# Kernel optimization log

Measured on AMD Instinct MI355X. Metric: run time of the kernel, lower is better.

## Reference

```python
"""One hybrid decoder layer (macaron FFN pair around a parallel head-group token mixer).

Layer l:
  h = h + 1/2 * SwiGLU_1(RMSNorm(h))
  u = RMSNorm(h) @ W_in_mix      (single combined projection, columns partitioned among head groups)
  y_pool = multi-scale causal pooling mixer (4 channel groups, windows 2/4/8/16)
  y_gla  = chunked gated linear attention (4 heads, low-rank data-dependent decay)
  h = h + concat(y_pool, y_gla) @ W_out_mix
  h = h + 1/2 * SwiGLU_2(RMSNorm(h))
Output = RMSNorm_final(h).

Inputs: x (BATCH, SEQ, D_MODEL) float32 plus per-layer parameters stacked on a leading DEPTH axis.
Output: (BATCH, SEQ, D_MODEL).
"""
import jax, jax.numpy as jnp
from jax import lax

D_MODEL = 2048
BATCH = 4
SEQ = 2048
DEPTH = 1

D_MIX = D_MODEL
D_POOL = D_MIX // 2
POOL_WINDOWS = (2, 4, 8, 16)
N_POOL_GROUPS = len(POOL_WINDOWS)
POOL_GROUP_DIM = D_POOL // N_POOL_GROUPS
D_GLA = D_MIX - D_POOL
GLA_HEADS = 4
GLA_DV = D_GLA // GLA_HEADS
GLA_DK_TOTAL = D_GLA // 2
GLA_DK = GLA_DK_TOTAL // GLA_HEADS
GLA_GATE_RANK = 16
GATE_LOGIT_NORMALIZER = 16.0
CHUNK = 64
D_IN = D_POOL + 2 * GLA_DK_TOTAL + 2 * D_GLA + GLA_GATE_RANK
D_FF = 5632
EPS = 1e-6


def rmsnorm(x, g):
    xf = x.astype(jnp.float32)
    y = xf * lax.rsqrt(jnp.mean(xf * xf, axis=-1, keepdims=True) + EPS)
    return (y * g.astype(jnp.float32)).astype(x.dtype)


def swiglu(h, w_in, w_out):
    gu = h @ w_in
    gate, up = gu[..., :D_FF], gu[..., D_FF:]
    return (jax.nn.silu(gate) * up) @ w_out


def pool_mixer(u, w_pool, pool_scale):
    """u: (B, S, D_POOL). Trailing-window means (cumulative-sum form) minus the token,
    then per-group linear map and per-channel scale."""
    B, S, _ = u.shape
    uf = u.astype(jnp.float32).reshape(B, S, N_POOL_GROUPS, POOL_GROUP_DIM)
    cs = jnp.cumsum(uf, axis=1)
    pos1 = jnp.arange(1, S + 1, dtype=jnp.int32)
    means = []
    for gi, w in enumerate(POOL_WINDOWS):
        c = cs[:, :, gi]
        shifted = jnp.pad(c, ((0, 0), (w, 0), (0, 0)))[:, :S]
        cnt = jnp.minimum(pos1, w).astype(jnp.float32)[None, :, None]
        means.append((c - shifted) / cnt)
    pooled = jnp.stack(means, axis=2) - uf
    y = jnp.einsum('bsgc,gcd->bsgd', pooled.astype(u.dtype), w_pool)
    return y.reshape(B, S, D_POOL) * pool_scale


def gla_mixer(q, k, v, g_out, gate_lr, w_alpha, b_alpha, gla_norm):
    """Chunked gated linear attention. q,k: (B,S,DK_TOTAL); v,g_out: (B,S,D_GLA); gate_lr: (B,S,RANK)."""
    B, S, _ = q.shape
    N = S // CHUNK
    log_alpha = jax.nn.log_sigmoid((gate_lr @ w_alpha + b_alpha).astype(jnp.float32)) / GATE_LOGIT_NORMALIZER

    def heads(t, d):
        return t.astype(jnp.float32).reshape(B, N, CHUNK, GLA_HEADS, d).transpose(0, 3, 1, 2, 4)

    qh = heads(q, GLA_DK) * (GLA_DK ** -0.5)
    kh = heads(k, GLA_DK)
    vh = heads(v, GLA_DV)
    bcum = jnp.cumsum(heads(log_alpha, GLA_DK), axis=3)
    b_last = bcum[:, :, :, -1:]
    q_dec = qh * jnp.exp(bcum)
    k_inv = kh * jnp.exp(-bcum)
    k_tail = kh * jnp.exp(b_last - bcum)

    mask = jnp.tril(jnp.ones((CHUNK, CHUNK), dtype=bool))
    scores = jnp.where(mask, jnp.einsum('bhnid,bhnjd->bhnij', q_dec, k_inv), 0.0)
    o_intra = jnp.einsum('bhnij,bhnjv->bhniv', scores, vh)

    kv_chunk = jnp.einsum('bhncd,bhncv->bhndv', k_tail, vh)
    decay_chunk = jnp.exp(b_last[:, :, :, 0])

    def step(state, inp):
        dec, kv = inp
        return state * dec[..., None] + kv, state

    init = jnp.zeros((B, GLA_HEADS, GLA_DK, GLA_DV), jnp.float32)
    _, states = lax.scan(step, init, (decay_chunk.transpose(2, 0, 1, 3), kv_chunk.transpose(2, 0, 1, 3, 4)))
    states = states.transpose(1, 2, 0, 3, 4)
    o = o_intra + jnp.einsum('bhncd,bhndv->bhncv', q_dec, states)

    o = o * lax.rsqrt(jnp.mean(o * o, axis=-1, keepdims=True) + EPS) * gla_norm.astype(jnp.float32)
    o = o.transpose(0, 2, 3, 1, 4).reshape(B, S, D_GLA)
    return (o * jax.nn.silu(g_out.astype(jnp.float32))).astype(q.dtype)


def setup_inputs(seed: int = 0) -> dict:
    key = jax.random.key(seed)
    ks = jax.random.split(key, 16)
    f32 = jnp.float32

    def nrm(k, shape, fan_in):
        return jax.random.normal(k, shape, f32) * (fan_in ** -0.5)

    def gain(k, shape):
        return 1.0 + 0.02 * jax.random.normal(k, shape, f32)

    L = DEPTH
    return {
        "x": jax.random.normal(ks[0], (BATCH, SEQ, D_MODEL), f32),
        "ffn1_norm": gain(ks[1], (L, D_MODEL)),
        "ffn1_w_in": nrm(ks[2], (L, D_MODEL, 2 * D_FF), D_MODEL),
        "ffn1_w_out": nrm(ks[3], (L, D_FF, D_MODEL), D_FF),
        "mix_norm": gain(ks[4], (L, D_MODEL)),
        "w_in_mix": nrm(ks[5], (L, D_MODEL, D_IN), D_MODEL),
        "w_pool": nrm(ks[6], (L, N_POOL_GROUPS, POOL_GROUP_DIM, POOL_GROUP_DIM), POOL_GROUP_DIM),
        "pool_scale": 1.0 + 0.1 * jax.random.normal(ks[7], (L, D_POOL), f32),
        "w_alpha": nrm(ks[8], (L, GLA_GATE_RANK, GLA_DK_TOTAL), GLA_GATE_RANK),
        "b_alpha": 0.01 * jax.random.normal(ks[9], (L, GLA_DK_TOTAL), f32),
        "gla_norm": gain(ks[10], (L, GLA_DV)),
        "w_out_mix": nrm(ks[11], (L, D_MIX, D_MODEL), D_MIX),
        "ffn2_norm": gain(ks[12], (L, D_MODEL)),
        "ffn2_w_in": nrm(ks[13], (L, D_MODEL, 2 * D_FF), D_MODEL),
        "ffn2_w_out": nrm(ks[14], (L, D_FF, D_MODEL), D_FF),
        "final_norm": gain(ks[15], (D_MODEL,)),
    }


def reference(x, ffn1_norm, ffn1_w_in, ffn1_w_out, mix_norm, w_in_mix, w_pool, pool_scale,
              w_alpha, b_alpha, gla_norm, w_out_mix, ffn2_norm, ffn2_w_in, ffn2_w_out, final_norm):
    h = x
    o_q = D_POOL
    o_k = o_q + GLA_DK_TOTAL
    o_v = o_k + GLA_DK_TOTAL
    o_g = o_v + D_GLA
    o_r = o_g + D_GLA
    for l in range(DEPTH):
        h = h + 0.5 * swiglu(rmsnorm(h, ffn1_norm[l]), ffn1_w_in[l], ffn1_w_out[l])
        u = rmsnorm(h, mix_norm[l]) @ w_in_mix[l]
        y_pool = pool_mixer(u[..., :o_q], w_pool[l], pool_scale[l])
        y_gla = gla_mixer(u[..., o_q:o_k], u[..., o_k:o_v], u[..., o_v:o_g], u[..., o_g:o_r],
                          u[..., o_r:], w_alpha[l], b_alpha[l], gla_norm[l])
        h = h + jnp.concatenate([y_pool.astype(h.dtype), y_gla.astype(h.dtype)], axis=-1) @ w_out_mix[l]
        h = h + 0.5 * swiglu(rmsnorm(h, ffn2_norm[l]), ffn2_w_in[l], ffn2_w_out[l])
    return rmsnorm(h, final_norm)
```

## Files before the change

kernel.hip:

```cpp
#include <hip/hip_runtime.h>
#include <hip/hip_cooperative_groups.h>
#include <cstdio>
#include <cstdint>
namespace cg = cooperative_groups;
namespace pg8 {
#define PG8_LAS __attribute__((address_space(3)))
typedef unsigned short bf16_t;
typedef short bf16x8 __attribute__((ext_vector_type(8)));
typedef float f32x4 __attribute__((ext_vector_type(4)));
typedef unsigned u32x4 __attribute__((ext_vector_type(4)));
constexpr int BM = 256, BK = 64, HALF = 128, HTB = HALF * BK * 2  , STAGE_BYTES = 8 * HTB, NXCD = 8, WGM = 8;

__host__ __device__ __forceinline__ int lds_byte(int r, int c) { const int st = (r >> 4) * 2 + (c >> 5), rr = r & 15, cc = c & 31, ob = rr * 64 + cc * 2; return st * 1024 + (ob ^ (((ob >> 9) & 1) << 5)); }
__host__ __device__ __forceinline__ void stage_rc(int b, int& R, int& C) { const int st = b / 1024, sb = b % 1024, swz = sb ^ (((sb >> 9) & 1) << 5); R = (st >> 1) * 16 + swz / 64; C = (st & 1) * 32 + (swz % 64) / 2; }
__host__ __device__ __forceinline__ int perm32(int rho) { const int n = rho >> 4, i = rho & 15; return 8 * (i >> 2) + 4 * n + (i & 3); }

struct Unit { int pm, pn; };
struct Gemm { const bf16_t* A; const bf16_t* Bt; int M, N, K; };

struct StaticOrder {
    int nM, nN, nwg, G, c;
    __host__ __device__ void init(int M, int N, int G_, int c_) { nM = M / BM; nN = N / BM; nwg = nM * nN; G = G_; c = c_; }
    __host__ __device__ bool next(int i, Unit& u) const {
        const long L = (long)i * G + c; if (L >= nwg) return false;
        int wgid = (int)L; { const int q = nwg / NXCD, r = nwg % NXCD, xcd = wgid % NXCD, off = wgid / NXCD; wgid = (xcd < r ? xcd * (q + 1) : r * (q + 1) + (xcd - r) * q) + off; }
        const int nig = WGM * nN, gid = wgid / nig, fm = gid * WGM, gsz = (nM - fm) < WGM ? (nM - fm) : WGM;
        u.pm = fm + ((wgid % nig) % gsz); u.pn = (wgid % nig) / gsz; return true;
    }
    __device__ __forceinline__ void a_ready(const Unit&) const {}
    __device__ __forceinline__ void done(const Unit&) const {}
};

__device__ __forceinline__ unsigned cvt_pk_bf16(float lo, float hi) { unsigned r; asm volatile("v_cvt_pk_bf16_f32 %0, %1, %2" : "=v"(r) : "v"(lo), "v"(hi)); return r; }
typedef float f32x2 __attribute__((ext_vector_type(2)));
constexpr float RMS_EPS = 1e-6f;
typedef unsigned u32x2 __attribute__((ext_vector_type(2)));
__device__ __forceinline__ float silu_f(float g) { return g * __builtin_amdgcn_rcpf(1.0f + __builtin_amdgcn_exp2f(-1.44269504089f * g)); }

struct EpiSwiGLU {
    static constexpr bool PERM = true, AFTER_DRAIN = false;
    bf16_t* O; int ldc; const float* rowss; float inv_d;
    __device__ __forceinline__ void operator()(const f32x4 (&acc)[2][2][4][2], const Unit& u, int wr, int wc, int fr, int fq) const {
        const int row0 = u.pm * BM + wr * 64 + fr, col0 = u.pn * HALF + wc * 32 + 8 * fq;
#pragma unroll
        for (int ai = 0; ai < 2; ++ai)
#pragma unroll
            for (int m = 0; m < 4; ++m) {
                const int row = row0 + ai * HALF + m * 16;
                const float rs = rsqrtf(rowss[row] * inv_d + RMS_EPS);
                const f32x4 g0 = acc[ai][0][m][0] * rs, g1 = acc[ai][0][m][1] * rs, u0 = acc[ai][1][m][0] * rs, u1 = acc[ai][1][m][1] * rs;
                u32x4 w;
                w.x = cvt_pk_bf16(silu_f(g0[0]) * u0[0], silu_f(g0[1]) * u0[1]); w.y = cvt_pk_bf16(silu_f(g0[2]) * u0[2], silu_f(g0[3]) * u0[3]);
                w.z = cvt_pk_bf16(silu_f(g1[0]) * u1[0], silu_f(g1[1]) * u1[1]); w.w = cvt_pk_bf16(silu_f(g1[2]) * u1[2], silu_f(g1[3]) * u1[3]);
                *(u32x4*)(O + (size_t)row * ldc + col0) = w;
            }
    }
};
// ... 130 lines not shown
            PG8_WAIT_L(8); PG8_BAR; PG8_WAIT_L(0); PG8_MMA(0, 0, At, B0); PG8_BAR; PG8_SCHED;
            PG8_LDB(B1, 1, 1); PG8_STAGE(PG8_SB(1, 0), b3, voffB);
            PG8_BAR; PG8_WAIT_L(0); PG8_MMA(0, 1, At, B1); PG8_BAR;
            PG8_LDA(At, 1, 1); PG8_STAGE(PG8_SA(1, 0), a3, voffA);
            PG8_BAR; PG8_WAIT_L(0); PG8_MMA(1, 0, At, B0); PG8_BAR; PG8_SCHED;
            PG8_STAGE(PG8_SB(1, 1), b3 + hstep, voffB);
            PG8_WAIT_V(6); PG8_BAR; PG8_MMA(1, 1, At, B1); PG8_BAR;
            }
        }
        if constexpr (ALIGN_EPI) { if (wr == 0) PG8_BAR; }
        if constexpr (!Epi::AFTER_DRAIN) { E(acc, cur, wr, wc, fr, fq); S.done(cur); }
        if (!has_next) break;
#pragma unroll
        for (int a = 0; a < 2; ++a)
#pragma unroll
            for (int b = 0; b < 2; ++b)
#pragma unroll
                for (int m = 0; m < 4; ++m)
#pragma unroll
                    for (int n = 0; n < 2; ++n) acc[a][b][m][n] = (f32x4){0.f, 0.f, 0.f, 0.f};
        cur = nxt; cA = nA; cB = nB; ++ui;
        if constexpr (ALIGN_EPI) { if (wr == 1) PG8_BAR; }
    }
    PG8_WAIT_V(0);
    if constexpr (!ALIGN_EPI) { if (wr == 0) PG8_BAR; }
    PG8_BAR;
    if constexpr (Epi::AFTER_DRAIN) { E.fused(acc, cur, wr, wc, fr, fq, lds, wid, lane); S.done(cur); }
#undef PG8_SA
#undef PG8_SB
#undef PG8_STAGE
#undef PG8_LDA
#undef PG8_LDB
#undef PG8_MMA
#undef PG8_WAIT_V
#undef PG8_WAIT_L
#undef PG8_BAR
#undef PG8_SCHED
}
}
using pg8::bf16_t; using pg8::bf16x8; using pg8::f32x4; using pg8::u32x4; using pg8::u32x2; using pg8::cvt_pk_bf16; using pg8::silu_f; using pg8::RMS_EPS;
#define LAS __attribute__((address_space(3)))
#define LDS_WAIT() asm volatile("s_waitcnt lgkmcnt(0)" ::: "memory")

constexpr int DM = 2048, SEQ = 2048, M = 8192, DFF = 5632, DIN = 4112, DU = 4096;
constexpr int OQ = 1024, OKK = 1536, OV = 2048, OG = 3072;
constexpr int NWAVES = 8, NTHR = 512;
constexpr float INV_DM = 1.0f / 2048.0f;

constexpr size_t MiB = 1u << 20;
constexpr size_t WS_ROWSS = 0;
constexpr size_t WS_GL = 256 * 1024;
constexpr size_t WS_DEC = 1 * MiB;
constexpr size_t WS_W1IN = 2 * MiB, WS_W1OUT = 46 * MiB, WS_WMIX = 68 * MiB, WS_WPOOL = 85 * MiB, WS_WOUT = 86 * MiB, WS_W2IN = 94 * MiB, WS_W2OUT = 138 * MiB;
constexpr size_t WS_A = 160 * MiB, WS_ACT = 192 * MiB, WS_U = 192 * MiB, WS_Y = 256 * MiB, WS_KVT = 2 * MiB, WS_END = 288 * MiB;

constexpr int RING_BYTES = 131072, LDS_BYTES = 147456;

__device__ __forceinline__ unsigned f2bf(float f) { unsigned u = __builtin_bit_cast(unsigned, f); return (u + 0x7fffu + ((u >> 16) & 1u)) >> 16; }
__device__ __forceinline__ unsigned pk2(float lo, float hi) { return f2bf(lo) | (f2bf(hi) << 16); }
__device__ __forceinline__ float bf_lo(unsigned v) { return __builtin_bit_cast(float, v << 16); }
__device__ __forceinline__ float bf_hi(unsigned v) { return __builtin_bit_cast(float, v & 0xffff0000u); }
__device__ __forceinline__ float wave_sum(float v) {
#pragma unroll
    for (int o = 1; o < 64; o <<= 1) v += __shfl_xor(v, o);
    return v;
}
#define MFMA16(a, b, c) __builtin_amdgcn_mfma_f32_16x16x32_bf16((a), (b), (c), 0, 0, 0)

__device__ __forceinline__ int swiglu_row(int n) { return n < DFF ? ((n >> 7) * 256 + (n & 127)) : (((n - DFF) >> 7) * 256 + 128 + ((n - DFF) & 127)); }
__device__ __forceinline__ void transpose_item(const float* W, int K, int N, bf16_t* WT, int mode, LAS float* scr, int item, int lane) {
    const int nblk = (N + 31) / 32, kb = item / nblk, nb = item % nblk, k0 = 64 * kb, n0 = 32 * nb;
    const int rsub = lane >> 3, n4 = (lane & 7) * 4; const bool ok = (n0 + n4) < N;
    f32x4 v[8];
#pragma unroll
    for (int i = 0; i < 8; ++i) v[i] = ok ? *(const f32x4*)(W + (size_t)(k0 + 8 * i + rsub) * N + n0 + n4) : (f32x4){0.f, 0.f, 0.f, 0.f};
#pragma unroll
    for (int i = 0; i < 8; ++i) { LAS float* d = scr + (8 * i + rsub) * 33 + n4; d[0] = v[i][0]; d[1] = v[i][1]; d[2] = v[i][2]; d[3] = v[i][3]; }
    LDS_WAIT();
    const int c = lane & 7;
#pragma unroll
    for (int j = 0; j < 4; ++j) { const int n = (lane >> 3) + 8 * j; const LAS float* s = scr + (8 * c) * 33 + n;
        u32x4 o; o.x = pk2(s[0 * 33], s[1 * 33]); o.y = pk2(s[2 * 33], s[3 * 33]); o.z = pk2(s[4 * 33], s[5 * 33]); o.w = pk2(s[6 * 33], s[7 * 33]);
        const int nn = n0 + n;
        if (nn < N) { const int drow = mode == 1 ? swiglu_row(nn) : nn; *(u32x4*)(WT + (size_t)drow * K + k0 + 8 * c) = o; } }
    LDS_WAIT();
}

struct Args { const float* in[16]; float* out; unsigned char* ws; int ph_lo, ph_hi; };

__device__ __forceinline__ void p0_prologue(const Args& a, LAS unsigned char* lds, int gw, int NGW, int lane, int wave) {
    unsigned char* ws = a.ws;
    LAS float* scr = (LAS float*)(lds + wave * 16384);
    constexpr int I_IN = (DM / 64) * (2 * DFF / 32), I_OUT = (DFF / 64) * (DM / 32), I_MIX = (DM / 64) * ((DIN + 31) / 32), I_POOL1 = (256 / 64) * (256 / 32), I_O = (DM / 64) * (DM / 32);
    constexpr int NITEMS = 2 * I_IN + 2 * I_OUT + I_MIX + 4 * I_POOL1 + I_O;
    for (int it = gw; it < NITEMS; it += NGW) {
        int r = it;
        if (r < I_IN) { transpose_item(a.in[2], DM, 2 * DFF, (bf16_t*)(ws + WS_W1IN), 1, scr, r, lane); continue; } r -= I_IN;
        if (r < I_OUT) { transpose_item(a.in[3], DFF, DM, (bf16_t*)(ws + WS_W1OUT), 0, scr, r, lane); continue; } r -= I_OUT;
        if (r < I_MIX) { transpose_item(a.in[5], DM, DIN, (bf16_t*)(ws + WS_WMIX), 0, scr, r, lane); continue; } r -= I_MIX;
        if (r < 4 * I_POOL1) { const int g = r / I_POOL1; transpose_item(a.in[6] + g * 65536, 256, 256, (bf16_t*)(ws + WS_WPOOL) + g * 65536, 0, scr, r % I_POOL1, lane); continue; } r -= 4 * I_POOL1;
        if (r < I_O) { transpose_item(a.in[11], DM, DM, (bf16_t*)(ws + WS_WOUT), 0, scr, r, lane); continue; } r -= I_O;
        if (r < I_IN) { transpose_item(a.in[13], DM, 2 * DFF, (bf16_t*)(ws + WS_W2IN), 1, scr, r, lane); continue; } r -= I_IN;
        transpose_item(a.in[14], DFF, DM, (bf16_t*)(ws + WS_W2OUT), 0, scr, r, lane);
    }
    const float* x = a.in[0]; const float* g1 = a.in[1]; bf16_t* A = (bf16_t*)(ws + WS_A); float* rowss = (float*)(ws + WS_ROWSS);
    for (int m = gw; m < M; m += NGW) {
        const f32x4* xr = (const f32x4*)(x + (size_t)m * DM) + lane; const f32x4* gr = (const f32x4*)g1 + lane;
// ... 25 lines not shown
        __syncthreads();
    }
}

__device__ __forceinline__ void pool_task(int task, const bf16_t* U, const bf16_t* WpT, const float* pool_scale, bf16_t* Y, LAS unsigned char* lds, int tid, int wave, int lane) {
    const int tt = task >> 2, g = task & 3, T0 = 64 * tt, p0 = T0 % SEQ, w = 2 << g;
    const int fr = lane & 15, fq = lane >> 4;
    LAS bf16_t* UL = (LAS bf16_t*)lds;
    LAS bf16_t* PA = (LAS bf16_t*)(lds + 40960);
#pragma unroll
    for (int i = 0; i < 5; ++i) { const int ch = tid + 512 * i, r = ch >> 5, c16 = ch & 31, pos = p0 - 16 + r;
        u32x4 v = {0u, 0u, 0u, 0u};
        if (pos >= 0) v = *(const u32x4*)(U + (size_t)(T0 - 16 + r) * DU + g * 256 + c16 * 8);
        *(LAS u32x4*)(UL + r * 256 + c16 * 8) = v; }
    __syncthreads();
    {
        const int cp = tid & 127, tq = tid >> 7, i0 = 16 * tq;
        const LAS unsigned* UL32 = (const LAS unsigned*)UL; LAS unsigned* PA32 = (LAS unsigned*)PA;
        float s0 = 0.f, s1 = 0.f;
        for (int s = i0 - w + 1; s < i0; ++s) { const unsigned v = UL32[(s + 16) * 128 + cp]; s0 += bf_lo(v); s1 += bf_hi(v); }
        for (int i = i0; i < i0 + 16; ++i) {
            const unsigned v = UL32[(i + 16) * 128 + cp]; const float a0 = bf_lo(v), a1 = bf_hi(v);
            s0 += a0; s1 += a1;
            const int pos = p0 + i; const int cnt = (pos + 1) < w ? (pos + 1) : w; const float inv = 1.0f / (float)cnt;
            PA32[i * 132 + cp] = cvt_pk_bf16(s0 * inv - a0, s1 * inv - a1);
            const unsigned o = UL32[(i - w + 1 + 16) * 128 + cp]; s0 -= bf_lo(o); s1 -= bf_hi(o);
        }
    }
    __syncthreads();
    f32x4 acc[4][2];
#pragma unroll
    for (int mt = 0; mt < 4; ++mt)
#pragma unroll
        for (int nt = 0; nt < 2; ++nt) acc[mt][nt] = (f32x4){0.f, 0.f, 0.f, 0.f};
    const bf16_t* wp = WpT + (size_t)g * 65536 + (size_t)(32 * wave + fr) * 256 + 8 * fq;
#pragma unroll
    for (int ks = 0; ks < 8; ++ks) {
        bf16x8 wf[2];
#pragma unroll
        for (int nt = 0; nt < 2; ++nt) wf[nt] = *(const bf16x8*)(wp + nt * 16 * 256 + 32 * ks);
#pragma unroll
        for (int mt = 0; mt < 4; ++mt) { const bf16x8 af = *(const LAS bf16x8*)(PA + (16 * mt + fr) * 264 + 32 * ks + 8 * fq);
#pragma unroll
            for (int nt = 0; nt < 2; ++nt) acc[mt][nt] = MFMA16(wf[nt], af, acc[mt][nt]); }
    }
#pragma unroll
    for (int nt = 0; nt < 2; ++nt) { const int n = 32 * wave + 16 * nt + 4 * fq; const f32x4 sc = *(const f32x4*)(pool_scale + g * 256 + n);
#pragma unroll
        for (int mt = 0; mt < 4; ++mt) { const f32x4 v = acc[mt][nt] * sc; u32x2 o; o.x = cvt_pk_bf16(v[0], v[1]); o.y = cvt_pk_bf16(v[2], v[3]);
            *(u32x2*)(Y + (size_t)(T0 + 16 * mt + fr) * DM + g * 256 + n) = o; } }
    __syncthreads();
}

__device__ __forceinline__ void gla_bcum(const float* GL, const float* w_alpha, const float* b_alpha, int T0, int h, LAS float* GLs, LAS float* BC, LAS float* SEG, int tid) {
    for (int i = tid; i < 1024; i += NTHR) GLs[i] = GL[(size_t)T0 * 16 + i];
    const int d = tid & 127, q = tid >> 7;
    float wa[16];
#pragma unroll
    for (int r = 0; r < 16; ++r) wa[r] = w_alpha[r * 512 + h * 128 + d];
    const float ba = b_alpha[h * 128 + d];
    __syncthreads();
    float c = 0.f;
#pragma unroll 4
    for (int tt = 0; tt < 16; ++tt) { const int t = 16 * q + tt; float z = ba;
#pragma unroll
        for (int r = 0; r < 16; ++r) z += GLs[t * 16 + r] * wa[r];
        const float ls = fminf(z, 0.f) - log1pf(expf(-fabsf(z)));
        c += ls * 0.0625f; BC[t * 128 + d] = c; }
    SEG[q * 128 + d] = c;
    __syncthreads();
    float off = 0.f;
    for (int qq = 0; qq < q; ++qq) off += SEG[qq * 128 + d];
    if (q > 0) {
#pragma unroll 4
        for (int tt = 0; tt < 16; ++tt) BC[(16 * q + tt) * 128 + d] += off; }
    __syncthreads();
}
__device__ __forceinline__ u32x4 pack8(const unsigned (&b)[8]) { u32x4 o; o.x = b[0] | (b[1] << 16); o.y = b[2] | (b[3] << 16); o.z = b[4] | (b[5] << 16); o.w = b[6] | (b[7] << 16); return o; }
__device__ __forceinline__ void gla_stage_vt(const bf16_t* U, int T0, int h, LAS bf16_t* VT, int tid) {
    const int dvp = tid & 127, cgrp = tid >> 7;
#pragma unroll
    for (int hf = 0; hf < 2; ++hf) { const int c8 = 16 * cgrp + 8 * hf; unsigned a[8], b[8];
#pragma unroll
        for (int cc = 0; cc < 8; ++cc) { const unsigned vv = *(const unsigned*)(U + (size_t)(T0 + c8 + cc) * DU + OV + h * 256 + 2 * dvp); a[cc] = vv & 0xffffu; b[cc] = vv >> 16; }
        *(LAS u32x4*)(VT + (2 * dvp) * 72 + c8) = pack8(a); *(LAS u32x4*)(VT + (2 * dvp + 1) * 72 + c8) = pack8(b); }
}
constexpr int GL_OFF = 0, BC_OFF = 4096, SEG_OFF = 36864;
__device__ __forceinline__ void gla_kv_task(int task, const bf16_t* U, const float* GL, const float* w_alpha, const float* b_alpha, float* KVT, float* DEC, LAS unsigned char* lds, int tid, int wave, int lane) {
    const int b = task >> 7, h = (task >> 5) & 3, n = task & 31, T0 = b * SEQ + n * 64;
    const int fr = lane & 15, fq = lane >> 4;
    LAS float* GLs = (LAS float*)(lds + GL_OFF); LAS float* BC = (LAS float*)(lds + BC_OFF); LAS float* SEG = (LAS float*)(lds + SEG_OFF);
    LAS bf16_t* KT = (LAS bf16_t*)(lds + 38912);
    LAS bf16_t* VT = (LAS bf16_t*)(lds + 57344);
    gla_bcum(GL, w_alpha, b_alpha, T0, h, GLs, BC, SEG, tid);
    { const int dp = tid & 63, cg8 = tid >> 6; const float bl0 = BC[63 * 128 + 2 * dp], bl1 = BC[63 * 128 + 2 * dp + 1]; unsigned k0[8], k1[8];
#pragma unroll
      for (int cc = 0; cc < 8; ++cc) { const int c = 8 * cg8 + cc; const unsigned kv = *(const unsigned*)(U + (size_t)(T0 + c) * DU + OKK + h * 128 + 2 * dp);
          k0[cc] = f2bf(bf_lo(kv) * expf(bl0 - BC[c * 128 + 2 * dp])); k1[cc] = f2bf(bf_hi(kv) * expf(bl1 - BC[c * 128 + 2 * dp + 1])); }
      *(LAS u32x4*)(KT + (2 * dp) * 72 + 8 * cg8) = pack8(k0); *(LAS u32x4*)(KT + (2 * dp + 1) * 72 + 8 * cg8) = pack8(k1); }
    gla_stage_vt(U, T0, h, VT, tid);
    __syncthreads();
    f32x4 acc[2][8];
#pragma unroll
    for (int mt = 0; mt < 2; ++mt)
#pragma unroll
        for (int nt = 0; nt < 8; ++nt) acc[mt][nt] = (f32x4){0.f, 0.f, 0.f, 0.f};
#pragma unroll
    for (int ks = 0; ks < 2; ++ks) { bf16x8 vf[2];
#pragma unroll
        for (int mt = 0; mt < 2; ++mt) vf[mt] = *(const LAS bf16x8*)(VT + (32 * wave + 16 * mt + fr) * 72 + 32 * ks + 8 * fq);
#pragma unroll
        for (int nt = 0; nt < 8; ++nt) { const bf16x8 kf = *(const LAS bf16x8*)(KT + (16 * nt + fr) * 72 + 32 * ks + 8 * fq);
#pragma unroll
            for (int mt = 0; mt < 2; ++mt) acc[mt][nt] = MFMA16(kf, vf[mt], acc[mt][nt]); } }
    float* kvp = KVT + (size_t)task * 32768;
#pragma unroll
    for (int mt = 0; mt < 2; ++mt)
#pragma unroll
        for (int nt = 0; nt < 8; ++nt) *(f32x4*)(kvp + (32 * wave + 16 * mt + fr) * 128 + 16 * nt + 4 * fq) = acc[mt][nt];
    if (tid < 128) DEC[task * 128 + tid] = expf(BC[63 * 128 + tid]);
    __syncthreads();
}
__device__ __forceinline__ void gla_scan_phase(float* KVT, const float* DEC, int G, int tid) {
    for (int e = blockIdx.x * NTHR + tid; e < 16 * 8192; e += G * NTHR) {
        const int bh = e >> 13, e4 = e & 8191, dk0 = (e4 * 4) & 127;
        f32x4 st = {0.f, 0.f, 0.f, 0.f};
        for (int n0 = 0; n0 < 32; n0 += 8) { f32x4 kv[8], dc[8];
#pragma unroll
            for (int j = 0; j < 8; ++j) { kv[j] = *(const f32x4*)(KVT + (size_t)(bh * 32 + n0 + j) * 32768 + e4 * 4); dc[j] = *(const f32x4*)(DEC + (bh * 32 + n0 + j) * 128 + dk0); }
#pragma unroll
            for (int j = 0; j < 8; ++j) { *(f32x4*)(KVT + (size_t)(bh * 32 + n0 + j) * 32768 + e4 * 4) = st; st = st * dc[j] + kv[j]; } }
    }
}
__device__ __forceinline__ void gla_out_task(int task, const bf16_t* U, const float* GL, const float* w_alpha, const float* b_alpha, const float* KVT, const float* gla_norm, bf16_t* Y, LAS unsigned char* lds, int tid, int wave, int lane) {
    const int b = task >> 7, h = (task >> 5) & 3, n = task & 31, T0 = b * SEQ + n * 64;
    const int fr = lane & 15, fq = lane >> 4;
    LAS float* GLs = (LAS float*)(lds + GL_OFF); LAS float* BC = (LAS float*)(lds + BC_OFF); LAS float* SEG = (LAS float*)(lds + SEG_OFF);
    LAS bf16_t* QD = (LAS bf16_t*)(lds + 38912);
    LAS bf16_t* KI = (LAS bf16_t*)(lds + 56320);
    LAS bf16_t* SC = (LAS bf16_t*)(lds + 73728);
    LAS bf16_t* VT = (LAS bf16_t*)(lds + 82944);
    LAS float* RS = (LAS float*)(lds + 119808);
    gla_bcum(GL, w_alpha, b_alpha, T0, h, GLs, BC, SEG, tid);
    { const int dp = tid & 63, cg8 = tid >> 6; LAS unsigned* QD32 = (LAS unsigned*)QD; LAS unsigned* KI32 = (LAS unsigned*)KI; const float qs = 0.08838834764831845f;
#pragma unroll
      for (int cc = 0; cc < 8; ++cc) { const int c = 8 * cg8 + cc; const bf16_t* up = U + (size_t)(T0 + c) * DU + h * 128 + 2 * dp;
          const unsigned q2 = *(const unsigned*)(up + OQ), k2 = *(const unsigned*)(up + OKK); const float b0 = BC[c * 128 + 2 * dp], b1 = BC[c * 128 + 2 * dp + 1];
          QD32[c * 68 + dp] = cvt_pk_bf16(bf_lo(q2) * qs * expf(b0), bf_hi(q2) * qs * expf(b1));
          KI32[c * 68 + dp] = cvt_pk_bf16(bf_lo(k2) * expf(-b0), bf_hi(k2) * expf(-b1)); } }
    gla_stage_vt(U, T0, h, VT, tid);
    __syncthreads();
    { const int it = wave & 3, jp = wave >> 2;
#pragma unroll
      for (int jj = 0; jj < 2; ++jj) { const int jt = 2 * jp + jj; f32x4 s = {0.f, 0.f, 0.f, 0.f};
          if (jt <= it) {
#pragma unroll
              for (int ks = 0; ks < 4; ++ks) { const bf16x8 kf = *(const LAS bf16x8*)(KI + (16 * jt + fr) * 136 + 32 * ks + 8 * fq); const bf16x8 qf = *(const LAS bf16x8*)(QD + (16 * it + fr) * 136 + 32 * ks + 8 * fq);
                  s = MFMA16(kf, qf, s); } }
          const int i = 16 * it + fr, j0 = 16 * jt + 4 * fq;
          u32x2 o; o.x = cvt_pk_bf16(j0 + 0 <= i ? s[0] : 0.f, j0 + 1 <= i ? s[1] : 0.f); o.y = cvt_pk_bf16(j0 + 2 <= i ? s[2] : 0.f, j0 + 3 <= i ? s[3] : 0.f);
          *(LAS u32x2*)(SC + i * 72 + j0) = o; } }
    __syncthreads();
    f32x4 acc[4][2];
#pragma unroll
    for (int mt = 0; mt < 4; ++mt)
#pragma unroll
        for (int nt = 0; nt < 2; ++nt) acc[mt][nt] = (f32x4){0.f, 0.f, 0.f, 0.f};
#pragma unroll
    for (int ks = 0; ks < 2; ++ks) { bf16x8 vf[2];
#pragma unroll
        for (int nt = 0; nt < 2; ++nt) vf[nt] = *(const LAS bf16x8*)(VT + (32 * wave + 16 * nt + fr) * 72 + 32 * ks + 8 * fq);
#pragma unroll
        for (int mt = 0; mt < 4; ++mt) { const bf16x8 sf = *(const LAS bf16x8*)(SC + (16 * mt + fr) * 72 + 32 * ks + 8 * fq);
#pragma unroll
            for (int nt = 0; nt < 2; ++nt) acc[mt][nt] = MFMA16(vf[nt], sf, acc[mt][nt]); } }
    const float* stp = KVT + (size_t)task * 32768;
#pragma unroll
    for (int ks = 0; ks < 4; ++ks) { bf16x8 sf[2];
#pragma unroll
        for (int nt = 0; nt < 2; ++nt) { const float* p = stp + (32 * wave + 16 * nt + fr) * 128 + 32 * ks + 8 * fq; const f32x4 lo = *(const f32x4*)p, hi = *(const f32x4*)(p + 4);
            u32x4 w; w.x = cvt_pk_bf16(lo[0], lo[1]); w.y = cvt_pk_bf16(lo[2], lo[3]); w.z = cvt_pk_bf16(hi[0], hi[1]); w.w = cvt_pk_bf16(hi[2], hi[3]); sf[nt] = __builtin_bit_cast(bf16x8, w); }
#pragma unroll
        for (int mt = 0; mt < 4; ++mt) { const bf16x8 qf = *(const LAS bf16x8*)(QD + (16 * mt + fr) * 136 + 32 * ks + 8 * fq);
#pragma unroll
            for (int nt = 0; nt < 2; ++nt) acc[mt][nt] = MFMA16(sf[nt], qf, acc[mt][nt]); } }
#pragma unroll
    for (int mt = 0; mt < 4; ++mt) { float s = 0.f;
#pragma unroll
        for (int nt = 0; nt < 2; ++nt) { const f32x4 v = acc[mt][nt]; s += (v[0] * v[0] + v[1] * v[1]) + (v[2] * v[2] + v[3] * v[3]); }
        s += __shfl_xor(s, 16); s += __shfl_xor(s, 32);
        if (fq == 0) RS[wave * 64 + 16 * mt + fr] = s; }
    __syncthreads();
#pragma unroll
    for (int mt = 0; mt < 4; ++mt) { float tot = 0.f;
#pragma unroll
        for (int w8 = 0; w8 < 8; ++w8) tot += RS[w8 * 64 + 16 * mt + fr];
        const float rstd = rsqrtf(tot * (1.0f / 256.0f) + RMS_EPS); const int tok = T0 + 16 * mt + fr;
#pragma unroll
        for (int nt = 0; nt < 2; ++nt) { const int dv = 32 * wave + 16 * nt + 4 * fq; const f32x4 gn = *(const f32x4*)(gla_norm + dv);
            const u32x2 g2 = *(const u32x2*)(U + (size_t)tok * DU + OG + h * 256 + dv); const f32x4 v = acc[mt][nt] * rstd * gn;
            u32x2 o; o.x = cvt_pk_bf16(v[0] * silu_f(bf_lo(g2.x)), v[1] * silu_f(bf_hi(g2.x))); o.y = cvt_pk_bf16(v[2] * silu_f(bf_lo(g2.y)), v[3] * silu_f(bf_hi(g2.y)));
            *(u32x2*)(Y + (size_t)tok * DM + 1024 + h * 256 + dv) = o; } }
    __syncthreads();
}

__global__ void __launch_bounds__(NTHR, 2) mk_fwd(Args args) {
    extern __shared__ __attribute__((aligned(16))) unsigned char lds_raw[];
    LAS unsigned char* lds = (LAS unsigned char*)lds_raw;
    cg::grid_group grid = cg::this_grid();
    const int tid = threadIdx.x, lane = tid & 63, wave = __builtin_amdgcn_readfirstlane(tid >> 6);
    const int G = gridDim.x, bx = blockIdx.x;
    const int vcu = (G % 8 == 0) ? (bx % 8) * (G / 8) + bx / 8 : bx;
    const int gw = vcu * NWAVES + wave, NGW = G * NWAVES;
    unsigned char* ws = args.ws;
    float* rowss = (float*)(ws + WS_ROWSS); float* GL = (float*)(ws + WS_GL); float* DEC = (float*)(ws + WS_DEC);
    bf16_t* A = (bf16_t*)(ws + WS_A); bf16_t* ACT = (bf16_t*)(ws + WS_ACT); bf16_t* U = (bf16_t*)(ws + WS_U); bf16_t* Y = (bf16_t*)(ws + WS_Y); float* KVT = (float*)(ws + WS_KVT);
    const int lo = args.ph_lo, hi = args.ph_hi;
#define IN(k) (lo <= (k) && (k) < hi)
#define SEAM(k) do { if (IN(k) && IN((k) + 1)) grid.sync(); } while (0)

    if (IN(0)) { p0_prologue(args, lds, gw, NGW, lane, wave); }
    SEAM(0);
    if (IN(1)) { pg8::Gemm g{A, (const bf16_t*)(ws + WS_W1IN), M, 2 * DFF, DM}; pg8::StaticOrder S; S.init(M, 2 * DFF, G, bx);
        pg8::EpiSwiGLU E{ACT, DFF, rowss, INV_DM};
        pg8::gemm_phase<pg8::EpiSwiGLU, pg8::StaticOrder, true, true>(lds, g, S, E); }
    SEAM(1);
    if (IN(2)) { pg8::Gemm g{ACT, (const bf16_t*)(ws + WS_W1OUT), M, DM, DFF}; pg8::StaticOrder S; S.init(M, DM, G, bx);
        pg8::EpiResid E{args.in[0], args.out, 0.5f, A, args.in[4], rowss + M};
        pg8::gemm_phase<pg8::EpiResid, pg8::StaticOrder, true, true>(lds, g, S, E); }
    SEAM(2);
    if (IN(3)) { gatelr_phase(A, (const bf16_t*)(ws + WS_WMIX) + (size_t)DU * DM, rowss + M, GL, lds, G, tid, wave, lane);
        pg8::Gemm g{A, (const bf16_t*)(ws + WS_WMIX), M, DU, DM}; pg8::StaticOrder S; S.init(M, DU, G, bx);
        pg8::EpiScaleBf16 E{U, DU, rowss + M, INV_DM};
        pg8::gemm_phase<pg8::EpiScaleBf16, pg8::StaticOrder, true, true>(lds, g, S, E); }
    SEAM(3);
    if (IN(4)) { for (int t = bx; t < 1024; t += G) {
            if (t < 512) gla_kv_task(t, U, GL, args.in[8], args.in[9], KVT, DEC, lds, tid, wave, lane);
            else pool_task(t - 512, U, (const bf16_t*)(ws + WS_WPOOL), args.in[7], Y, lds, tid, wave, lane); } }
    SEAM(4);
    if (IN(5)) { gla_scan_phase(KVT, DEC, G, tid); }
    SEAM(5);
    if (IN(6)) { for (int t = bx; t < 512; t += G) gla_out_task(t, U, GL, args.in[8], args.in[9], KVT, args.in[10], Y, lds, tid, wave, lane); }
    SEAM(6);
    if (IN(7)) { pg8::Gemm g{Y, (const bf16_t*)(ws + WS_WOUT), M, DM, DM}; pg8::StaticOrder S; S.init(M, DM, G, bx);
        pg8::EpiResid E{args.out, args.out, 1.0f, A, args.in[12], rowss + 2 * M};
        pg8::gemm_phase<pg8::EpiResid, pg8::StaticOrder, true, true>(lds, g, S, E); }
    SEAM(7);
    if (IN(8)) { pg8::Gemm g{A, (const bf16_t*)(ws + WS_W2IN), M, 2 * DFF, DM}; pg8::StaticOrder S; S.init(M, 2 * DFF, G, bx);
        pg8::EpiSwiGLU E{ACT, DFF, rowss + 2 * M, INV_DM};
        pg8::gemm_phase<pg8::EpiSwiGLU, pg8::StaticOrder, true, true>(lds, g, S, E); }
    SEAM(8);
    if (IN(9)) { pg8::Gemm g{ACT, (const bf16_t*)(ws + WS_W2OUT), M, DM, DFF}; pg8::StaticOrder S; S.init(M, DM, G, bx);
        pg8::EpiResid E{args.out, args.out, 0.5f, nullptr, nullptr, rowss + 3 * M};
        pg8::gemm_phase<pg8::EpiResid, pg8::StaticOrder, true, true>(lds, g, S, E); }
    SEAM(9);
    if (IN(10)) { const float* fn = args.in[15];
        for (int m = gw; m < M; m += NGW) { f32x4* orow = (f32x4*)(args.out + (size_t)m * DM) + lane; const f32x4* gr = (const f32x4*)fn + lane;
            const float rs = rsqrtf(rowss[3 * M + m] * INV_DM + RMS_EPS);
#pragma unroll
            for (int j = 0; j < 8; ++j) { const f32x4 v = orow[64 * j]; orow[64 * j] = v * rs * gr[64 * j]; } } }
#undef IN
#undef SEAM
}

#ifndef MK_N_LAUNCHES
#define MK_N_LAUNCHES 1
#endif
extern "C" void kernel_launch(void* const* d_in, const int* in_sizes, int n_in, void* d_out, int out_size, void* d_ws, size_t ws_size, hipStream_t stream) {
    static int grid = 0;
    if (grid == 0) {
        if (n_in != 16 || out_size != M * DM || ws_size < WS_END) { fprintf(stderr, "kernel_launch: unexpected shapes (n_in %d out %d ws %zu)\n", n_in, out_size, ws_size); grid = -1; return; }
        int dev = 0, cus = 0, per_cu = 0;
        if (hipGetDevice(&dev) != hipSuccess || hipDeviceGetAttribute(&cus, hipDeviceAttributeMultiprocessorCount, dev) != hipSuccess) { grid = -1; return; }
        if (hipFuncSetAttribute((const void*)mk_fwd, hipFuncAttributeMaxDynamicSharedMemorySize, LDS_BYTES) != hipSuccess) { fprintf(stderr, "kernel_launch: hipFuncSetAttribute failed\n"); grid = -1; return; }
        if (hipOccupancyMaxActiveBlocksPerMultiprocessor(&per_cu, (const void*)mk_fwd, NTHR, LDS_BYTES) != hipSuccess || per_cu < 1) { fprintf(stderr, "kernel_launch: occupancy query says %d\n", per_cu); per_cu = 1; }
        (void)hipGetLastError();
        grid = cus;
    }
    if (grid < 0) return;
    Args a{};
    for (int i = 0; i < 16; ++i) a.in[i] = (const float*)d_in[i];
    a.out = (float*)d_out; a.ws = (unsigned char*)d_ws;
#if MK_N_LAUNCHES == 1
    a.ph_lo = 0; a.ph_hi = 11;
    void* kargs[] = {&a};
    hipError_t e = hipLaunchCooperativeKernel((const void*)mk_fwd, dim3(grid), dim3(NTHR), kargs, LDS_BYTES, stream);
    if (e != hipSuccess) fprintf(stderr, "kernel_launch: cooperative launch failed: %s (grid %d)\n", hipGetErrorString(e), grid);
#else
    for (int p = 0; p < 11; ++p) { a.ph_lo = p; a.ph_hi = p + 1; hipLaunchKernelGGL(mk_fwd, dim3(grid), dim3(NTHR), LDS_BYTES, stream, a); }
#endif
}
```

Baseline: 1.693 ms.

## Replace grid.sync with hierarchical XCD barrier and precompute GLA QD/KI in kv phase

Each grid.sync between phases is replaced by a custom two-level barrier: blocks first count in within their XCD, then across XCDs, using agent-scope atomics with a spin timeout. The GLA kv phase now also writes decay-scaled Q and inverse-decay-scaled K to global memory, so the output phase loads them instead of recomputing the cumulative decay. Exp and log use fast hardware intrinsics. A bf16 KV-state path is compiled in but switched off by default. The cost is extra workspace traffic and a barrier that depends on correct atomics, the memset and the timeout logic.

```diff
diff --git a/kernel.hip b/kernel.hip
--- a/kernel.hip
+++ b/kernel.hip
@@ -3,6 +3,9 @@
 #include <cstdio>
 #include <cstdint>
 namespace cg = cooperative_groups;
+#define B_FAST 1
+#define B_QK 1
+#define B_BF16 0
 namespace pg8 {
 #define PG8_LAS __attribute__((address_space(3)))
 typedef unsigned short bf16_t;
@@ -239,7 +242,7 @@
 constexpr size_t WS_GL = 256 * 1024;
 constexpr size_t WS_DEC = 1 * MiB;
 constexpr size_t WS_W1IN = 2 * MiB, WS_W1OUT = 46 * MiB, WS_WMIX = 68 * MiB, WS_WPOOL = 85 * MiB, WS_WOUT = 86 * MiB, WS_W2IN = 94 * MiB, WS_W2OUT = 138 * MiB;
-constexpr size_t WS_A = 160 * MiB, WS_ACT = 192 * MiB, WS_U = 192 * MiB, WS_Y = 256 * MiB, WS_KVT = 2 * MiB, WS_END = 288 * MiB;
+constexpr size_t WS_A = 160 * MiB, WS_ACT = 192 * MiB, WS_U = 192 * MiB, WS_Y = 256 * MiB, WS_KVT = 2 * MiB  , WS_ST = 288 * MiB  , WS_QD = 320 * MiB  , WS_KI = 328 * MiB, WS_END = 336 * MiB;
 
 constexpr int RING_BYTES = 131072, LDS_BYTES = 147456;
 
@@ -371,6 +374,27 @@
     __syncthreads();
 }
 
+#ifndef B_FAST
+#define B_FAST 1
+#endif
+#ifndef B_QK
+#define B_QK 1
+#endif
+#ifndef B_BF16
+#define B_BF16 1
+#endif
+#if B_FAST
+__device__ __forceinline__ float fexp(float x) { return __builtin_amdgcn_exp2f(x * 1.44269504089f); }
+__device__ __forceinline__ float flog1pexp(float na) { return __builtin_amdgcn_logf(1.0f + fexp(na)) * 0.69314718056f; }
+#else
+__device__ __forceinline__ float fexp(float x) { return expf(x); }
+__device__ __forceinline__ float flog1pexp(float na) { return log1pf(expf(na)); }
+#endif
+#if B_BF16
+typedef bf16_t kv_t;
+#else
+typedef float kv_t;
+#endif
 __device__ __forceinline__ void gla_bcum(const float* GL, const float* w_alpha, const float* b_alpha, int T0, int h, LAS float* GLs, LAS float* BC, LAS float* SEG, int tid) {
     for (int i = tid; i < 1024; i += NTHR) GLs[i] = GL[(size_t)T0 * 16 + i];
     const int d = tid & 127, q = tid >> 7;
@@ -384,7 +408,7 @@
     for (int tt = 0; tt < 16; ++tt) { const int t = 16 * q + tt; float z = ba;
 #pragma unroll
         for (int r = 0; r < 16; ++r) z += GLs[t * 16 + r] * wa[r];
-        const float ls = fminf(z, 0.f) - log1pf(expf(-fabsf(z)));
+        const float ls = fminf(z, 0.f) - flog1pexp(-fabsf(z));
         c += ls * 0.0625f; BC[t * 128 + d] = c; }
     SEG[q * 128 + d] = c;
     __syncthreads();
@@ -405,7 +429,7 @@
         *(LAS u32x4*)(VT + (2 * dvp) * 72 + c8) = pack8(a); *(LAS u32x4*)(VT + (2 * dvp + 1) * 72 + c8) = pack8(b); }
 }
 constexpr int GL_OFF = 0, BC_OFF = 4096, SEG_OFF = 36864;
-__device__ __forceinline__ void gla_kv_task(int task, const bf16_t* U, const float* GL, const float* w_alpha, const float* b_alpha, float* KVT, float* DEC, LAS unsigned char* lds, int tid, int wave, int lane) {
+__device__ __forceinline__ void gla_kv_task(int task, const bf16_t* U, const float* GL, const float* w_alpha, const float* b_alpha, kv_t* KVT, float* DEC, bf16_t* QDg, bf16_t* KIg, LAS unsigned char* lds, int tid, int wave, int lane) {
     const int b = task >> 7, h = (task >> 5) & 3, n = task & 31, T0 = b * SEQ + n * 64;
     const int fr = lane & 15, fq = lane >> 4;
     LAS float* GLs = (LAS float*)(lds + GL_OFF); LAS float* BC = (LAS float*)(lds + BC_OFF); LAS float* SEG = (LAS float*)(lds + SEG_OFF);
@@ -414,9 +438,23 @@
     gla_bcum(GL, w_alpha, b_alpha, T0, h, GLs, BC, SEG, tid);
     { const int dp = tid & 63, cg8 = tid >> 6; const float bl0 = BC[63 * 128 + 2 * dp], bl1 = BC[63 * 128 + 2 * dp + 1]; unsigned k0[8], k1[8];
 #pragma unroll
-      for (int cc = 0; cc < 8; ++cc) { const int c = 8 * cg8 + cc; const unsigned kv = *(const unsigned*)(U + (size_t)(T0 + c) * DU + OKK + h * 128 + 2 * dp);
-          k0[cc] = f2bf(bf_lo(kv) * expf(bl0 - BC[c * 128 + 2 * dp])); k1[cc] = f2bf(bf_hi(kv) * expf(bl1 - BC[c * 128 + 2 * dp + 1])); }
-      *(LAS u32x4*)(KT + (2 * dp) * 72 + 8 * cg8) = pack8(k0); *(LAS u32x4*)(KT + (2 * dp + 1) * 72 + 8 * cg8) = pack8(k1); }
+      for (int cc = 0; cc < 8; ++cc) { const int c = 8 * cg8 + cc; const bf16_t* up = U + (size_t)(T0 + c) * DU + h * 128 + 2 * dp;
+          const unsigned k2 = *(const unsigned*)(up + OKK); const float b0 = BC[c * 128 + 2 * dp], b1 = BC[c * 128 + 2 * dp + 1];
+          const float kl = bf_lo(k2), kh = bf_hi(k2);
+          k0[cc] = f2bf(kl * fexp(bl0 - b0)); k1[cc] = f2bf(kh * fexp(bl1 - b1));
+#if B_QK
+          const unsigned q2 = *(const unsigned*)(up + OQ); const float qs = 0.08838834764831845f;
+          *(unsigned*)(QDg + (size_t)(T0 + c) * 512 + h * 128 + 2 * dp) = cvt_pk_bf16(bf_lo(q2) * qs * fexp(b0), bf_hi(q2) * qs * fexp(b1));
+          *(unsigned*)(KIg + (size_t)(T0 + c) * 512 + h * 128 + 2 * dp) = cvt_pk_bf16(kl * fexp(-b0), kh * fexp(-b1));
+#endif
+      }
+      const int dk = 2 * dp;
+#if B_BF16
+      const int slot = (dk & ~31) | (((dk >> 2) & 1) << 4) | (((dk >> 3) & 3) << 2) | (dk & 3);
+#else
+      const int slot = dk;
+#endif
+      *(LAS u32x4*)(KT + slot * 72 + 8 * cg8) = pack8(k0); *(LAS u32x4*)(KT + (slot + 1) * 72 + 8 * cg8) = pack8(k1); }
     gla_stage_vt(U, T0, h, VT, tid);
     __syncthreads();
     f32x4 acc[2][8];
@@ -432,41 +470,78 @@
         for (int nt = 0; nt < 8; ++nt) { const bf16x8 kf = *(const LAS bf16x8*)(KT + (16 * nt + fr) * 72 + 32 * ks + 8 * fq);
 #pragma unroll
             for (int mt = 0; mt < 2; ++mt) acc[mt][nt] = MFMA16(kf, vf[mt], acc[mt][nt]); } }
-    float* kvp = KVT + (size_t)task * 32768;
+    kv_t* kvp = KVT + (size_t)task * 32768;
+#if B_BF16
 #pragma unroll
     for (int mt = 0; mt < 2; ++mt)
 #pragma unroll
+        for (int p = 0; p < 4; ++p) { const f32x4 v0 = acc[mt][2 * p], v1 = acc[mt][2 * p + 1];
+            u32x4 w; w.x = cvt_pk_bf16(v0[0], v0[1]); w.y = cvt_pk_bf16(v0[2], v0[3]); w.z = cvt_pk_bf16(v1[0], v1[1]); w.w = cvt_pk_bf16(v1[2], v1[3]);
+            *(u32x4*)(kvp + (32 * wave + 16 * mt + fr) * 128 + 32 * p + 8 * fq) = w; }
+#else
+#pragma unroll
+    for (int mt = 0; mt < 2; ++mt)
+#pragma unroll
         for (int nt = 0; nt < 8; ++nt) *(f32x4*)(kvp + (32 * wave + 16 * mt + fr) * 128 + 16 * nt + 4 * fq) = acc[mt][nt];
-    if (tid < 128) DEC[task * 128 + tid] = expf(BC[63 * 128 + tid]);
-    __syncthreads();
-}
-__device__ __forceinline__ void gla_scan_phase(float* KVT, const float* DEC, int G, int tid) {
+#endif
+    if (tid < 128) DEC[task * 128 + tid] = fexp(BC[63 * 128 + tid]);
+    __syncthreads();
+}
+__device__ __forceinline__ void gla_scan_phase(const kv_t* KVT, kv_t* ST, const float* DEC, int G, int tid) {
     for (int e = blockIdx.x * NTHR + tid; e < 16 * 8192; e += G * NTHR) {
         const int bh = e >> 13, e4 = e & 8191, dk0 = (e4 * 4) & 127;
         f32x4 st = {0.f, 0.f, 0.f, 0.f};
+#if B_BF16
+        for (int n0 = 0; n0 < 32; n0 += 16) { u32x2 kv[16]; f32x4 dc[16];
+#pragma unroll
+            for (int j = 0; j < 16; ++j) { kv[j] = *(const u32x2*)(KVT + (size_t)(bh * 32 + n0 + j) * 32768 + e4 * 4); dc[j] = *(const f32x4*)(DEC + (bh * 32 + n0 + j) * 128 + dk0); }
+#pragma unroll
+            for (int j = 0; j < 16; ++j) { u32x2 o; o.x = cvt_pk_bf16(st[0], st[1]); o.y = cvt_pk_bf16(st[2], st[3]);
+                *(u32x2*)(ST + (size_t)(bh * 32 + n0 + j) * 32768 + e4 * 4) = o;
+                const f32x4 k = {bf_lo(kv[j].x), bf_hi(kv[j].x), bf_lo(kv[j].y), bf_hi(kv[j].y)}; st = st * dc[j] + k; } }
+#else
         for (int n0 = 0; n0 < 32; n0 += 8) { f32x4 kv[8], dc[8];
 #pragma unroll
             for (int j = 0; j < 8; ++j) { kv[j] = *(const f32x4*)(KVT + (size_t)(bh * 32 + n0 + j) * 32768 + e4 * 4); dc[j] = *(const f32x4*)(DEC + (bh * 32 + n0 + j) * 128 + dk0); }
 #pragma unroll
-            for (int j = 0; j < 8; ++j) { *(f32x4*)(KVT + (size_t)(bh * 32 + n0 + j) * 32768 + e4 * 4) = st; st = st * dc[j] + kv[j]; } }
-    }
-}
-__device__ __forceinline__ void gla_out_task(int task, const bf16_t* U, const float* GL, const float* w_alpha, const float* b_alpha, const float* KVT, const float* gla_norm, bf16_t* Y, LAS unsigned char* lds, int tid, int wave, int lane) {
+            for (int j = 0; j < 8; ++j) { *(f32x4*)(ST + (size_t)(bh * 32 + n0 + j) * 32768 + e4 * 4) = st; st = st * dc[j] + kv[j]; } }
+#endif
+    }
+}
+__device__ __forceinline__ void gla_out_task(int task, const bf16_t* U, const float* GL, const float* w_alpha, const float* b_alpha, const bf16_t* QDg, const bf16_t* KIg, const kv_t* STg, const float* gla_norm, bf16_t* Y, LAS unsigned char* lds, int tid, int wave, int lane) {
     const int b = task >> 7, h = (task >> 5) & 3, n = task & 31, T0 = b * SEQ + n * 64;
     const int fr = lane & 15, fq = lane >> 4;
-    LAS float* GLs = (LAS float*)(lds + GL_OFF); LAS float* BC = (LAS float*)(lds + BC_OFF); LAS float* SEG = (LAS float*)(lds + SEG_OFF);
     LAS bf16_t* QD = (LAS bf16_t*)(lds + 38912);
     LAS bf16_t* KI = (LAS bf16_t*)(lds + 56320);
     LAS bf16_t* SC = (LAS bf16_t*)(lds + 73728);
     LAS bf16_t* VT = (LAS bf16_t*)(lds + 82944);
     LAS float* RS = (LAS float*)(lds + 119808);
-    gla_bcum(GL, w_alpha, b_alpha, T0, h, GLs, BC, SEG, tid);
-    { const int dp = tid & 63, cg8 = tid >> 6; LAS unsigned* QD32 = (LAS unsigned*)QD; LAS unsigned* KI32 = (LAS unsigned*)KI; const float qs = 0.08838834764831845f;
+    const kv_t* stp = STg + (size_t)task * 32768;
+#ifndef B_LATE
+#define B_LATE 0
+#endif
+#if B_BF16 && !B_LATE
+    bf16x8 stf[4][2];
+#pragma unroll
+    for (int ks = 0; ks < 4; ++ks)
+#pragma unroll
+        for (int nt = 0; nt < 2; ++nt) stf[ks][nt] = *(const bf16x8*)(stp + (32 * wave + 16 * nt + fr) * 128 + 32 * ks + 8 * fq);
+#endif
+#if B_QK
+#pragma unroll
+    for (int i = 0; i < 2; ++i) { const int ch = tid + 512 * i, r = ch >> 4, c16 = ch & 15;
+        *(LAS u32x4*)(QD + r * 136 + c16 * 8) = *(const u32x4*)(QDg + (size_t)(T0 + r) * 512 + h * 128 + c16 * 8);
+        *(LAS u32x4*)(KI + r * 136 + c16 * 8) = *(const u32x4*)(KIg + (size_t)(T0 + r) * 512 + h * 128 + c16 * 8); }
+#else
+    { LAS float* GLs = (LAS float*)(lds + GL_OFF); LAS float* BC = (LAS float*)(lds + BC_OFF); LAS float* SEG = (LAS float*)(lds + SEG_OFF);
+      gla_bcum(GL, w_alpha, b_alpha, T0, h, GLs, BC, SEG, tid);
+      const int dp = tid & 63, cg8 = tid >> 6; LAS unsigned* QD32 = (LAS unsigned*)QD; LAS unsigned* KI32 = (LAS unsigned*)KI; const float qs = 0.08838834764831845f;
 #pragma unroll
       for (int cc = 0; cc < 8; ++cc) { const int c = 8 * cg8 + cc; const bf16_t* up = U + (size_t)(T0 + c) * DU + h * 128 + 2 * dp;
           const unsigned q2 = *(const unsigned*)(up + OQ), k2 = *(const unsigned*)(up + OKK); const float b0 = BC[c * 128 + 2 * dp], b1 = BC[c * 128 + 2 * dp + 1];
-          QD32[c * 68 + dp] = cvt_pk_bf16(bf_lo(q2) * qs * expf(b0), bf_hi(q2) * qs * expf(b1));
-          KI32[c * 68 + dp] = cvt_pk_bf16(bf_lo(k2) * expf(-b0), bf_hi(k2) * expf(-b1)); } }
+          QD32[c * 68 + dp] = cvt_pk_bf16(bf_lo(q2) * qs * fexp(b0), bf_hi(q2) * qs * fexp(b1));
+          KI32[c * 68 + dp] = cvt_pk_bf16(bf_lo(k2) * fexp(-b0), bf_hi(k2) * fexp(-b1)); } }
+#endif
     gla_stage_vt(U, T0, h, VT, tid);
     __syncthreads();
     { const int it = wave & 3, jp = wave >> 2;
@@ -493,12 +568,19 @@
         for (int mt = 0; mt < 4; ++mt) { const bf16x8 sf = *(const LAS bf16x8*)(SC + (16 * mt + fr) * 72 + 32 * ks + 8 * fq);
 #pragma unroll
             for (int nt = 0; nt < 2; ++nt) acc[mt][nt] = MFMA16(vf[nt], sf, acc[mt][nt]); } }
-    const float* stp = KVT + (size_t)task * 32768;
 #pragma unroll
     for (int ks = 0; ks < 4; ++ks) { bf16x8 sf[2];
 #pragma unroll
-        for (int nt = 0; nt < 2; ++nt) { const float* p = stp + (32 * wave + 16 * nt + fr) * 128 + 32 * ks + 8 * fq; const f32x4 lo = *(const f32x4*)p, hi = *(const f32x4*)(p + 4);
-            u32x4 w; w.x = cvt_pk_bf16(lo[0], lo[1]); w.y = cvt_pk_bf16(lo[2], lo[3]); w.z = cvt_pk_bf16(hi[0], hi[1]); w.w = cvt_pk_bf16(hi[2], hi[3]); sf[nt] = __builtin_bit_cast(bf16x8, w); }
+        for (int nt = 0; nt < 2; ++nt) {
+#if B_BF16 && !B_LATE
+            sf[nt] = stf[ks][nt];
+#elif B_BF16
+            sf[nt] = *(const bf16x8*)(stp + (32 * wave + 16 * nt + fr) * 128 + 32 * ks + 8 * fq);
+#else
+            const float* p = stp + (32 * wave + 16 * nt + fr) * 128 + 32 * ks + 8 * fq; const f32x4 lo = *(const f32x4*)p, hi = *(const f32x4*)(p + 4);
+            u32x4 w; w.x = cvt_pk_bf16(lo[0], lo[1]); w.y = cvt_pk_bf16(lo[2], lo[3]); w.z = cvt_pk_bf16(hi[0], hi[1]); w.w = cvt_pk_bf16(hi[2], hi[3]); sf[nt] = __builtin_bit_cast(bf16x8, w);
+#endif
+        }
 #pragma unroll
         for (int mt = 0; mt < 4; ++mt) { const bf16x8 qf = *(const LAS bf16x8*)(QD + (16 * mt + fr) * 136 + 32 * ks + 8 * fq);
 #pragma unroll
@@ -523,6 +605,76 @@
     __syncthreads();
 }
 
+#define GAS __attribute__((address_space(1)))
+#define XB_TMO      128
+#define XB_XCNT(j)  (256  + 64 * (j))
+#define XB_XSUB(j)  (1280 + 64 * (j))
+#define XB_XGEN(j)  (2304 + 64 * (j))
+#define XB_TOP      3328
+#define XB_TOPGEN   3392
+#define XCD_BAR_WORDS 3456
+#define XB_SPIN_CAP (1u << 18)
+
+__device__ __forceinline__ unsigned xb_ld(unsigned* p)              { return __hip_atomic_load(p, __ATOMIC_RELAXED, __HIP_MEMORY_SCOPE_AGENT); }
+__device__ __forceinline__ unsigned xb_add(unsigned* p, unsigned v) { return __hip_atomic_fetch_add(p, v, __ATOMIC_RELAXED, __HIP_MEMORY_SCOPE_AGENT); }
+__device__ __forceinline__ unsigned xb_xcc_id() { return (unsigned)__builtin_amdgcn_s_getreg((3 << 11) | 20) & 0xFu; }
+#define XB_SPIN(cond, bar) do { unsigned _sp = 0; while (cond) { __builtin_amdgcn_s_sleep(1); \
+    if ((++_sp & 255u) == 0u) { if (xb_ld(&(bar)[XB_TMO])) break; if (_sp > XB_SPIN_CAP) { atomicAdd(&(bar)[XB_TMO], 1u); break; } } } } while (0)
+
+struct XcdBarrier {
+    unsigned* bar; unsigned x;
+    volatile LAS unsigned* st;
+};
+
+__device__ __forceinline__ XcdBarrier xcd_barrier_post(unsigned* bar, volatile LAS unsigned* st) {
+    XcdBarrier b; b.bar = bar; b.x = xb_xcc_id(); b.st = st;
+    if (threadIdx.x == 0) (void)xb_add(&bar[XB_XCNT(b.x)], 1u);
+    return b;
+}
+__device__ __forceinline__ void xcd_barrier_complete(unsigned* bar, unsigned x, unsigned& nloc, unsigned& nx) {
+    const unsigned G = gridDim.x * gridDim.y * gridDim.z;
+    unsigned sum, cnt, mine, sp = 0u;
+    for (;;) {
+        sum = 0u; cnt = 0u; mine = 0u;
+#pragma unroll
+        for (unsigned j = 0; j < 16; ++j) { const unsigned c = xb_ld(&bar[XB_XCNT(j)]); sum += c; cnt += (c > 0u) ? 1u : 0u; mine = (j == x) ? c : mine; }
+        if (sum == G) break;
+        __builtin_amdgcn_s_sleep(1);
+        if ((++sp & 255u) == 0u) { if (xb_ld(&bar[XB_TMO])) break; if (sp > XB_SPIN_CAP) { atomicAdd(&bar[XB_TMO], 1u); break; } }
+    }
+    nloc = mine > 0u ? mine : 1u; nx = cnt > 0u ? cnt : 1u;
+}
+
+__device__ __forceinline__ void xcd_barrier(const XcdBarrier& b) {
+    asm volatile("s_waitcnt vmcnt(0)" ::: "memory");
+    __syncthreads();
+    if (threadIdx.x == 0) {
+        unsigned* bar = b.bar;
+        __builtin_amdgcn_s_waitcnt(0);
+        unsigned nloc = b.st[0], nx = b.st[1];
+        if (nloc == 0u) { xcd_barrier_complete(bar, b.x, nloc, nx); b.st[0] = nloc; b.st[1] = nx; }
+        const unsigned old = xb_add(&bar[XB_XSUB(b.x)], 1u);
+        const unsigned gen = old / nloc;
+        if (old + 1u == (gen + 1u) * nloc) {
+            __builtin_amdgcn_fence(__ATOMIC_RELEASE, "agent");
+            asm volatile("s_waitcnt vmcnt(0)" ::: "memory");
+            const unsigned og = xb_add(&bar[XB_TOP], 1u);
+            const unsigned tg = og / nx;
+            if (og + 1u == (tg + 1u) * nx) xb_add(&bar[XB_TOPGEN], 1u);
+            else XB_SPIN(xb_ld(&bar[XB_TOPGEN]) == tg, bar);
+            __builtin_amdgcn_fence(__ATOMIC_ACQUIRE, "agent");
+            xb_add(&bar[XB_XGEN(b.x)], 1u);
+            asm volatile("s_waitcnt vmcnt(0)" ::: "memory");
+        } else {
+            XB_SPIN(xb_ld(&bar[XB_XGEN(b.x)]) == gen, bar);
+            __builtin_amdgcn_fence(__ATOMIC_ACQUIRE, "agent");
+            asm volatile("s_waitcnt vmcnt(0)" ::: "memory");
+        }
+    }
+    __syncthreads();
+}
+
+constexpr size_t WS_BAR = 1 * MiB + 512 * 1024;
 __global__ void __launch_bounds__(NTHR, 2) mk_fwd(Args args) {
     extern __shared__ __attribute__((aligned(16))) unsigned char lds_raw[];
     LAS unsigned char* lds = (LAS unsigned char*)lds_raw;
@@ -533,10 +685,14 @@
     const int gw = vcu * NWAVES + wave, NGW = G * NWAVES;
     unsigned char* ws = args.ws;
     float* rowss = (float*)(ws + WS_ROWSS); float* GL = (float*)(ws + WS_GL); float* DEC = (float*)(ws + WS_DEC);
-    bf16_t* A = (bf16_t*)(ws + WS_A); bf16_t* ACT = (bf16_t*)(ws + WS_ACT); bf16_t* U = (bf16_t*)(ws + WS_U); bf16_t* Y = (bf16_t*)(ws + WS_Y); float* KVT = (float*)(ws + WS_KVT);
+    bf16_t* A = (bf16_t*)(ws + WS_A); bf16_t* ACT = (bf16_t*)(ws + WS_ACT); bf16_t* U = (bf16_t*)(ws + WS_U); bf16_t* Y = (bf16_t*)(ws + WS_Y); kv_t* KVT = (kv_t*)(ws + WS_KVT); kv_t* ST = B_BF16 ? (kv_t*)(ws + WS_ST) : KVT; bf16_t* QDg = (bf16_t*)(ws + WS_QD); bf16_t* KIg = (bf16_t*)(ws + WS_KI);
     const int lo = args.ph_lo, hi = args.ph_hi;
+    if (tid < 2) ((volatile LAS unsigned*)(lds + RING_BYTES))[tid] = 0u;
+    __syncthreads();
+    const XcdBarrier bar = xcd_barrier_post((unsigned*)(ws + WS_BAR), (volatile LAS unsigned*)(lds + RING_BYTES));
+    if (hi > 1000) grid.sync();
 #define IN(k) (lo <= (k) && (k) < hi)
-#define SEAM(k) do { if (IN(k) && IN((k) + 1)) grid.sync(); } while (0)
+#define SEAM(k) do { if (IN(k) && IN((k) + 1)) xcd_barrier(bar); } while (0)
 
     if (IN(0)) { p0_prologue(args, lds, gw, NGW, lane, wave); }
     SEAM(0);
@@ -554,12 +710,12 @@
         pg8::gemm_phase<pg8::EpiScaleBf16, pg8::StaticOrder, true, true>(lds, g, S, E); }
     SEAM(3);
     if (IN(4)) { for (int t = bx; t < 1024; t += G) {
-            if (t < 512) gla_kv_task(t, U, GL, args.in[8], args.in[9], KVT, DEC, lds, tid, wave, lane);
+            if (t < 512) gla_kv_task(t, U, GL, args.in[8], args.in[9], KVT, DEC, QDg, KIg, lds, tid, wave, lane);
             else pool_task(t - 512, U, (const bf16_t*)(ws + WS_WPOOL), args.in[7], Y, lds, tid, wave, lane); } }
     SEAM(4);
-    if (IN(5)) { gla_scan_phase(KVT, DEC, G, tid); }
+    if (IN(5)) { gla_scan_phase(KVT, ST, DEC, G, tid); }
     SEAM(5);
-    if (IN(6)) { for (int t = bx; t < 512; t += G) gla_out_task(t, U, GL, args.in[8], args.in[9], KVT, args.in[10], Y, lds, tid, wave, lane); }
+    if (IN(6)) { for (int t = bx; t < 512; t += G) gla_out_task(t, U, GL, args.in[8], args.in[9], QDg, KIg, ST, args.in[10], Y, lds, tid, wave, lane); }
     SEAM(6);
     if (IN(7)) { pg8::Gemm g{Y, (const bf16_t*)(ws + WS_WOUT), M, DM, DM}; pg8::StaticOrder S; S.init(M, DM, G, bx);
         pg8::EpiResid E{args.out, args.out, 1.0f, A, args.in[12], rowss + 2 * M};
@@ -597,6 +753,7 @@
         grid = cus;
     }
     if (grid < 0) return;
+    if (hipMemsetAsync((char*)d_ws + WS_BAR, 0, XCD_BAR_WORDS * 4, stream) != hipSuccess) { fprintf(stderr, "kernel_launch: memset failed\n"); return; }
     Args a{};
     for (int i = 0; i < 16; ++i) a.in[i] = (const float*)d_in[i];
     a.out = (float*)d_out; a.ws = (unsigned char*)d_ws;
```

After: 1.415 ms. 16.4% less time.
